# Kernel tuning notes

Measured on AMD Instinct MI355X. Metric: run time of the kernel, lower is better.

Reference implementation:

```python
import jax, jax.numpy as jnp
from jax import lax
import numpy as np

D_MODEL = 1024
BATCH = 8
SEQ = 4096
DEPTH = 2
DEC_BATCH = 2
DEC_SEQ = 8192

GRID_W = 64
HEAD_DIM = 64
RW_HEADS = D_MODEL // 256
AT_HEADS = D_MODEL // 128
AT_KV_HEADS = AT_HEADS // 4
AT_GROUP = AT_HEADS // AT_KV_HEADS
ML_HEADS = D_MODEL // 256
RW_W = RW_HEADS * HEAD_DIM
AT_W = AT_HEADS * HEAD_DIM
AT_KV_W = AT_KV_HEADS * HEAD_DIM
ML_W = ML_HEADS * HEAD_DIM
MIX_W = RW_W + AT_W + ML_W
DECAY_LORA = 64
AAA_LORA = 64
GATE_LORA = 128
D_FF = 4 * D_MODEL
Q_BLOCK = 128
ML_CHUNK = 64
ROPE_THETA = 10000.0
NORM_EPS = 1e-6
RW_LN_EPS = 64e-5
RW_COLS = 3 * RW_W + 2 * DECAY_LORA + 2 * AAA_LORA + GATE_LORA
AT_COLS = AT_W + 2 * AT_KV_W
ML_COLS = 4 * ML_W + 4 * ML_HEADS
N_IN = RW_COLS + AT_COLS + ML_COLS


def split_cols(t, sizes):
    idx = np.cumsum(sizes)[:-1].tolist()
    return jnp.split(t, idx, axis=-1)


def rmsnorm(x, g):
    xf = x.astype(jnp.float32)
    y = xf * lax.rsqrt(jnp.mean(xf * xf, axis=-1, keepdims=True) + NORM_EPS)
    return (y * g.astype(jnp.float32)).astype(x.dtype)


def neighbours(y):
    prev = jnp.pad(y[:, :-1], ((0, 0), (1, 0), (0, 0)))
    nxt = jnp.pad(y[:, 1:], ((0, 0), (0, 1), (0, 0)))
    return prev, nxt


def flip_t(t):
    return jnp.flip(t, axis=1)


def rwkv_scan(r, w, k, v, kk, a):
    B, S, H, N = r.shape
    xs = tuple(jnp.moveaxis(t, 1, 0) for t in (r, w, k, v, kk, a))

    def step(st, inp):
        rt, wt, kt, vt, kkt, at = inp
        sa = jnp.einsum('bhij,bhj->bhi', st, -kkt)
        st = st * wt[:, :, None, :] + sa[..., None] * (kkt * at)[:, :, None, :] + vt[..., None] * kt[:, :, None, :]
        yt = jnp.einsum('bhij,bhj->bhi', st, rt)
        return st, yt

    s0 = jnp.zeros((B, H, N, N), jnp.float32)
    _, ys = lax.scan(step, s0, xs)
    return jnp.moveaxis(ys, 0, 1)


def rwkv_mixer(cols, w0, w2, a0, a2, g2, k_k, k_a, r_k, ln_w, ln_b):
    B, S, _ = cols.shape
    r, k, v, wd, ad, gd = split_cols(cols, [RW_W, RW_W, RW_W, 2 * DECAY_LORA, 2 * AAA_LORA, GATE_LORA])
    heads = lambda t: t.reshape(B, S, RW_HEADS, HEAD_DIM)
    kk = heads(k * k_k)
    kk = kk / jnp.maximum(jnp.sqrt(jnp.sum(kk * kk, axis=-1, keepdims=True)), 1e-12)
    g = jax.nn.sigmoid(gd) @ g2
    rh, vh = heads(r), heads(v)
    wkv = 0.0
    bonus = 0.0
    for d in range(2):
        wl = jnp.tanh(wd[..., d * DECAY_LORA:(d + 1) * DECAY_LORA]) @ w2[d]
        decay = jnp.exp(-jnp.exp(-jax.nn.softplus(-(w0[d] + wl)) - 0.5))
        a = jax.nn.sigmoid(a0[d] + ad[..., d * AAA_LORA:(d + 1) * AAA_LORA] @ a2[d])
        kd = heads(k * (1.0 + (a - 1.0) * k_a))
        seq_in = (rh, heads(decay), kd, vh, kk, heads(a))
        if d == 0:
            y_d = rwkv_scan(*seq_in)
        else:
            y_d = flip_t(rwkv_scan(*[flip_t(t) for t in seq_in]))
        wkv = wkv + y_d
        bonus = bonus + jnp.sum(rh * kd * r_k, axis=-1, keepdims=True) * vh
    mu = jnp.mean(wkv, axis=-1, keepdims=True)
    var = jnp.mean(jnp.square(wkv - mu), axis=-1, keepdims=True)
    y = ((wkv - mu) * lax.rsqrt(var + RW_LN_EPS)).reshape(B, S, RW_W) * ln_w + ln_b
    return (y + bonus.reshape(B, S, RW_W)) * g


def rope_tables(seq_len):
    rows = seq_len // GRID_W
    row_idx, col_idx = jnp.meshgrid(jnp.arange(rows), jnp.arange(GRID_W), indexing='ij')
    row = row_idx.reshape(-1).astype(jnp.float32)
    col = col_idx.reshape(-1).astype(jnp.float32)
    n_freq = HEAD_DIM // 4
    inv = ROPE_THETA ** (-jnp.arange(n_freq, dtype=jnp.float32) / n_freq)
    ang_r = row[:, None] * inv
    ang_c = col[:, None] * inv
    ang = jnp.concatenate([ang_r, ang_r, ang_c, ang_c], axis=-1)
    return jnp.cos(ang), jnp.sin(ang)


def rotate_halves(x):
    n_freq = HEAD_DIM // 4
    xs = x.reshape(x.shape[:-1] + (2, 2, n_freq))
    rot = jnp.stack([-xs[..., 1, :], xs[..., 0, :]], axis=-2)
    return rot.reshape(x.shape)


def attention_mixer(cols, q_norm, k_norm, cos, sin):
    B, S, _ = cols.shape
    q, k, v = split_cols(cols, [AT_W, AT_KV_W, AT_KV_W])
    q = rmsnorm(q.reshape(B, S, AT_KV_HEADS, AT_GROUP, HEAD_DIM), q_norm)
    k = rmsnorm(k.reshape(B, S, AT_KV_HEADS, HEAD_DIM), k_norm)
    v = v.reshape(B, S, AT_KV_HEADS, HEAD_DIM)
    q = q * cos[None, :, None, None, :] + rotate_halves(q) * sin[None, :, None, None, :]
    k = k * cos[None, :, None, :] + rotate_halves(k) * sin[None, :, None, :]
    q = q * (HEAD_DIM ** -0.5)
    nq = S // Q_BLOCK
    qb = q.reshape(B, nq, Q_BLOCK, AT_KV_HEADS, AT_GROUP, HEAD_DIM).transpose(1, 0, 2, 3, 4, 5)

    def one_block(q_blk):
        s = jnp.einsum('bqhgd,bkhd->bhgqk', q_blk, k)
        p = jax.nn.softmax(s.astype(jnp.float32), axis=-1)
        return jnp.einsum('bhgqk,bkhd->bqhgd', p, v)

    o = lax.map(one_block, qb)
    return o.transpose(1, 0, 2, 3, 4, 5).reshape(B, S, AT_W)


def mlstm_chunked(q, k, v, ig, lf):
    B, S, H, Dh = q.shape
    L = ML_CHUNK
    nc = S // L
    to_c = lambda t: t.reshape(B, nc, L, H, Dh).transpose(0, 3, 1, 2, 4)
    to_g = lambda t: t.reshape(B, nc, L, H).transpose(0, 3, 1, 2)
    q, k, v = to_c(q), to_c(k), to_c(v)
    ig, lf = to_g(ig), to_g(lf)
    b = jnp.cumsum(lf, axis=-1)
    bL = b[..., -1]
    g = bL[..., None] - b + ig
    mg = jnp.max(g, axis=-1)
    wgt = jnp.exp(g - mg[..., None])
    Kc = jnp.einsum('bhcl,bhcld,bhcle->bhcde', wgt, v, k)
    Nc = jnp.einsum('bhcl,bhcle->bhce', wgt, k)

    def step(carry, inp):
        C, n, m = carry
        bl, mgc, kc, ncc = inp
        m_new = jnp.maximum(bl + m, mgc)
        a1 = jnp.exp(bl + m - m_new)
        a2 = jnp.exp(mgc - m_new)
        C_new = a1[..., None, None] * C + a2[..., None, None] * kc
        n_new = a1[..., None] * n + a2[..., None] * ncc
        return (C_new, n_new, m_new), (C, n, m)

    xs = (jnp.moveaxis(bL, 2, 0), jnp.moveaxis(mg, 2, 0), jnp.moveaxis(Kc, 2, 0), jnp.moveaxis(Nc, 2, 0))
    init = (jnp.zeros((B, H, Dh, Dh), jnp.float32), jnp.zeros((B, H, Dh), jnp.float32), jnp.zeros((B, H), jnp.float32))
    _, (Cp, Np, Mp) = lax.scan(step, init, xs)
    Cp = jnp.moveaxis(Cp, 0, 2)
    Np = jnp.moveaxis(Np, 0, 2)
    Mp = jnp.moveaxis(Mp, 0, 2)
    lower = jnp.tril(jnp.ones((L, L), dtype=bool))
    Dm = jnp.where(lower, b[..., :, None] - b[..., None, :] + ig[..., None, :], -jnp.inf)
    inter = b + Mp[..., None]
    m_t = jnp.maximum(jnp.max(Dm, axis=-1), inter)
    P = jnp.exp(Dm - m_t[..., None]) * jnp.einsum('bhctd,bhcsd->bhcts', q, k)
    sc = jnp.exp(inter - m_t)
    num = jnp.einsum('bhcts,bhcsd->bhctd', P, v) + sc[..., None] * jnp.einsum('bhcde,bhcte->bhctd', Cp, q)
    den = jnp.sum(P, axis=-1) + sc * jnp.einsum('bhce,bhcte->bhct', Np, q)
    h = num / jnp.maximum(jnp.abs(den), jnp.exp(-m_t))[..., None]
    return h.transpose(0, 2, 3, 1, 4).reshape(B, S, H, Dh)


def mlstm_mixer(cols, conv_w, i_bias, f_bias, norm_w):
    B, S, _ = cols.shape
    qk, v, o, ig, fg = split_cols(cols, [2 * ML_W, ML_W, ML_W, 2 * ML_HEADS, 2 * ML_HEADS])
    prev, nxt = neighbours(qk)
    qk = jax.nn.silu(conv_w[0] * prev + conv_w[1] * qk + conv_w[2] * nxt)
    q, k = split_cols(qk, [ML_W, ML_W])
    heads = lambda t: t.reshape(B, S, ML_HEADS, HEAD_DIM)
    q, k, v = heads(q), heads(k) * (HEAD_DIM ** -0.5), heads(v)
    h = 0.0
    for d in range(2):
        ig_d = ig[..., d * ML_HEADS:(d + 1) * ML_HEADS] + i_bias[d]
        lf_d = jax.nn.log_sigmoid(fg[..., d * ML_HEADS:(d + 1) * ML_HEADS] + f_bias[d])
        if d == 0:
            h = h + mlstm_chunked(q, k, v, ig_d, lf_d)
        else:
            h = h + flip_t(mlstm_chunked(flip_t(q), flip_t(k), flip_t(v), flip_t(ig_d), flip_t(lf_d)))
    h = rmsnorm(h, norm_w.reshape(ML_HEADS, HEAD_DIM)).reshape(B, S, ML_W)
    return jax.nn.sigmoid(o) * h


def trunk(x, P):
    S = x.shape[1]
    cos, sin = rope_tables(S)
    for l in range(DEPTH):
        xin = rmsnorm(x, P['norm1_g'][l])
        proj = (xin @ P['w_in'][l]).astype(jnp.float32)
        rw, at, ml = split_cols(proj, [RW_COLS, AT_COLS, ML_COLS])
        prev, nxt = neighbours(rw)
        rw = rw + (0.5 * (prev + nxt) - rw) * P['rw_mu'][l]
        y_rw = rwkv_mixer(rw, P['rw_w0'][l], P['rw_w2'][l], P['rw_a0'][l], P['rw_a2'][l], P['rw_g2'][l],
                          P['rw_kk'][l], P['rw_ka'][l], P['rw_rk'][l], P['rw_lnw'][l], P['rw_lnb'][l])
        y_at = attention_mixer(at, P['at_qn'][l], P['at_kn'][l], cos, sin)
        y_ml = mlstm_mixer(ml, P['ml_conv'][l], P['ml_ib'][l], P['ml_fb'][l], P['ml_nw'][l])
        mix = jnp.concatenate([y_rw, y_at, y_ml], axis=-1).astype(x.dtype)
        h = x + mix @ P['w_out'][l]
        hn = rmsnorm(h, P['norm2_g'][l])
        x = h + jnp.square(jax.nn.relu(hn @ P['mlp_w1'][l])) @ P['mlp_w2'][l]
    return rmsnorm(x, P['final_g'])


def setup_inputs(seed: int = 0) -> dict:
    key = jax.random.key(seed)
    ks = jax.random.split(key, 32)
    f32 = jnp.float32
    nrm = lambda k, shape, s: jax.random.normal(k, shape, f32) * s
    gain = lambda k, shape: 1.0 + 0.02 * jax.random.normal(k, shape, f32)
    f_bias = jnp.broadcast_to(jnp.linspace(3.0, 6.0, ML_HEADS, dtype=f32), (DEPTH, 2, ML_HEADS))
    return {
        "x_prompt": jax.random.normal(ks[0], (BATCH, SEQ, D_MODEL), f32),
        "x_sample": jax.random.normal(ks[1], (DEC_BATCH, DEC_SEQ, D_MODEL), f32),
        "norm1_g": gain(ks[2], (DEPTH, D_MODEL)),
        "w_in": nrm(ks[3], (DEPTH, D_MODEL, N_IN), D_MODEL ** -0.5),
        "rw_mu": jax.random.uniform(ks[4], (DEPTH, RW_COLS), f32),
        "rw_w0": nrm(ks[5], (DEPTH, 2, RW_W), 1.0) + 0.5,
        "rw_w2": nrm(ks[6], (DEPTH, 2, DECAY_LORA, RW_W), 0.3 * DECAY_LORA ** -0.5),
        "rw_a0": nrm(ks[7], (DEPTH, 2, RW_W), 0.1),
        "rw_a2": nrm(ks[8], (DEPTH, 2, AAA_LORA, RW_W), 0.3 * AAA_LORA ** -0.5),
# ... rest of the reference not shown
```

## Files before the change

### kernel.hip

```cpp
#include <hip/hip_runtime.h>
#include <hip/hip_cooperative_groups.h>
#include <cstdio>
#include <cstdint>
namespace cg = cooperative_groups;
namespace pg8 {
#define PG8_LAS __attribute__((address_space(3)))
typedef unsigned short bf16_t;
typedef short bf16x8 __attribute__((ext_vector_type(8)));
typedef float f32x4 __attribute__((ext_vector_type(4)));
typedef unsigned u32x4 __attribute__((ext_vector_type(4)));
constexpr int BM = 256, BK = 64, HALF = 128, HTB = HALF * BK * 2  , STAGE_BYTES = 8 * HTB, NXCD = 8, WGM = 8;

__host__ __device__ __forceinline__ int lds_byte(int r, int c) { const int st = (r >> 4) * 2 + (c >> 5), rr = r & 15, cc = c & 31, ob = rr * 64 + cc * 2; return st * 1024 + (ob ^ (((ob >> 9) & 1) << 5)); }
__host__ __device__ __forceinline__ void stage_rc(int b, int& R, int& C) { const int st = b / 1024, sb = b % 1024, swz = sb ^ (((sb >> 9) & 1) << 5); R = (st >> 1) * 16 + swz / 64; C = (st & 1) * 32 + (swz % 64) / 2; }
__host__ __device__ __forceinline__ int perm32(int rho) { const int n = rho >> 4, i = rho & 15; return 8 * (i >> 2) + 4 * n + (i & 3); }

struct Unit { int pm, pn; };
struct Gemm { const bf16_t* A; const bf16_t* Bt; int M, N, K; };

struct StaticOrder {
    int nM, nN, nwg, G, c;
    __host__ __device__ void init(int M, int N, int G_, int c_) { nM = M / BM; nN = N / BM; nwg = nM * nN; G = G_; c = c_; }
    __host__ __device__ bool next(int i, Unit& u) const {
        const long L = (long)i * G + c; if (L >= nwg) return false;
// ... 554 lines not shown
            if (gi < 3) { LAS float* dst = (gi == 0) ? XR : (gi == 1) ? XKD : XV; *(LAS f32x4*)(dst + t * 64 + c4) = x; } \
            else if (gi == 3) { \
                _Pragma("unroll") for (int j = 0; j < 4; ++j) { const float e = __expf(2.f * x[j]); x[j] = 1.f - 2.f * frcp(e + 1.f); } \
                u32x2 w; w.x = cvtpk(x[0], x[1]); w.y = cvtpk(x[2], x[3]); *(LAS u32x2*)(XWD + t * 72 + c4) = w; } \
            else { u32x2 w; w.x = cvtpk(x[0], x[1]); w.y = cvtpk(x[2], x[3]); *(LAS u32x2*)(XAD + t * 72 + c4) = w; } }
DI void rwkv_job(const KP& p, int l, int job, LAS unsigned char* lds, int tid) {
    int seq, h, dir, rpart; constexpr int nrows = 32;
    { int j = job; if (j < 32) { seq = 8 + (j >> 4); } else { j -= 32; seq = j >> 4; } h = (j >> 2) & 3; dir = (j >> 1) & 1; rpart = j & 1; }
    int start, len; seq_info(seq, start, len);
    const bf16_t* proj = (const bf16_t*)(p.ws + WS_R);
    bf16_t* mix = (bf16_t*)(p.ws + WS_X1);
    bf16_t* yb = (bf16_t*)(p.ws + WS_YB);
    float* cdot = (float*)(p.ws + WS_CDOT);
    const float* mu = p.in[4] + l * 1152;
    const int wave = tid >> 6, lane = tid & 63, r32 = lane & 31, hh = lane >> 5;
    LAS bf16_t* XWD = (LAS bf16_t*)(lds + RW_XWD); LAS bf16_t* XAD = (LAS bf16_t*)(lds + RW_XAD);
    LAS bf16_t* W2T = (LAS bf16_t*)(lds + RW_W2T); LAS bf16_t* A2T = (LAS bf16_t*)(lds + RW_A2T);
    { const float* w2 = p.in[6] + (size_t)((l * 2 + dir) * 64) * 256 + h * 64; const float* a2 = p.in[8] + (size_t)((l * 2 + dir) * 64) * 256 + h * 64;
#pragma unroll
      for (int i = 0; i < 8; ++i) { const int idx = tid + NTHR * i; const int mm = idx >> 6, c = idx & 63; W2T[c * 72 + mm] = f2bf(w2[mm * 256 + c]); A2T[c * 72 + mm] = f2bf(a2[mm * 256 + c]); } }
    const int nch = len >> 5;
    __syncthreads();
    if (tid < 256) {
        const int srow = tid >> 3, sj = (tid & 7) * 8;
        f32x4 Sa = {0.f, 0.f, 0.f, 0.f}, Sb = {0.f, 0.f, 0.f, 0.f};
        RW_BAR(); RW_BAR(); RW_BAR();
#define RW_LD(dst, arr, tt) const f32x4 dst##a = *(const LAS f32x4*)((arr) + (tt) * 64 + sj), dst##b = *(const LAS f32x4*)((arr) + (tt) * 64 + sj + 4)
        for (int ch = 0; ch < nch; ++ch) {
            LAS unsigned char* B = lds + (ch & 1) * RW_BUF;
            LAS float* XR = (LAS float*)(B + RW_XR); LAS float* XKD = (LAS float*)(B + RW_XKD); LAS float* XV = (LAS float*)(B + RW_XV);
            LAS float* WLW = (LAS float*)(B + RW_WLW); LAS float* ALB = (LAS float*)(B + RW_ALB); LAS float* KKN = (LAS float*)(B + RW_KKN);
            LAS float* YO = (LAS float*)(lds + RW_YO + (ch & 1) * 4096);
            f32x4 wa = *(const LAS f32x4*)(WLW + sj), wb = *(const LAS f32x4*)(WLW + sj + 4), ka = *(const LAS f32x4*)(KKN + sj), kb = *(const LAS f32x4*)(KKN + sj + 4);
            f32x4 ba = *(const LAS f32x4*)(ALB + sj), bb = *(const LAS f32x4*)(ALB + sj + 4), da = *(const LAS f32x4*)(XKD + sj), db = *(const LAS f32x4*)(XKD + sj + 4);
            f32x4 ra = *(const LAS f32x4*)(XR + sj), rb = *(const LAS f32x4*)(XR + sj + 4);
            float v = XV[rpart * 32 + srow];
#pragma unroll 8
            for (int t = 0; t < 32; ++t) {
                const int tn = (t < 31) ? t + 1 : 31;
                RW_LD(wn, WLW, tn); RW_LD(kn, KKN, tn); RW_LD(bn, ALB, tn); RW_LD(dn, XKD, tn); RW_LD(rn_, XR, tn);
                const float vn = XV[tn * 64 + rpart * 32 + srow];
                const f32x4 pa = Sa * ka + Sb * kb;
                float sa = (pa[0] + pa[1]) + (pa[2] + pa[3]);
                sa = -red8(sa);
                Sa = Sa * wa + sa * ba + v * da;
                Sb = Sb * wb + sa * bb + v * db;
                const f32x4 py = Sa * ra + Sb * rb;
                float y = (py[0] + py[1]) + (py[2] + py[3]);
                y = red8(y);
                YO[t * 32 + srow] = y;
                wa = wna; wb = wnb; ka = kna; kb = knb; ba = bna; bb = bnb; da = dna; db = dnb; ra = rn_a; rb = rn_b; v = vn;
                if (t == 19 || t == 23) RW_BAR();
            }
            RW_BAR();
        }
    } else {
        const int ptid = tid - 256;
        const int cli = ptid & 15, cc4 = cli * 4;
        const f32x4 w0v = *(const f32x4*)(p.in[5] + (l * 2 + dir) * 256 + h * 64 + cc4);
        const f32x4 a0v = *(const f32x4*)(p.in[7] + (l * 2 + dir) * 256 + h * 64 + cc4);
        const f32x4 kkw = *(const f32x4*)(p.in[10] + l * 256 + h * 64 + cc4);
        const f32x4 kaw = *(const f32x4*)(p.in[11] + l * 256 + h * 64 + cc4);
        const f32x4 rkw = *(const f32x4*)(p.in[12] + l * 256 + h * 64 + cc4);
        u32x2 rc[10], rp_[10], rn[10];
        const bf16_t* bq[10];
        const long bstep = dir ? -(long)32 * NPROJ : (long)32 * NPROJ;
#define RW_BQ(i_) { const int pt = ptid; RW_DECODE(i_) const int pos = dir ? (len - 1 - t) : t; bq[i_] = proj + (size_t)(start + pos) * NPROJ + col; }
        RW_BQ(0) RW_BQ(1) RW_BQ(2) RW_BQ(3) RW_BQ(4) RW_BQ(5) RW_BQ(6) RW_BQ(7) RW_BQ(8) RW_BQ(9)
        f32x4 mureg[5];
        { const int c4 = (ptid & 15) * 4;
          mureg[0] = *(const f32x4*)(mu + C_R + h * 64 + c4); mureg[1] = *(const f32x4*)(mu + C_K + h * 64 + c4); mureg[2] = *(const f32x4*)(mu + C_V + h * 64 + c4);
          mureg[3] = *(const f32x4*)(mu + C_WD + dir * 64 + c4); mureg[4] = *(const f32x4*)(mu + C_AD + dir * 64 + c4); }
        { int pt = ptid; RW_ISSUE(0); }
        for (int ch = -1; ch < nch; ++ch) {
            int pt = ptid; asm volatile("" : "+v"(pt));
            if (ch >= 1) {
                const int pc = ch - 1;
                LAS float* YO = (LAS float*)(lds + RW_YO + (pc & 1) * 4096); LAS float* CD = (LAS float*)(lds + RW_CD + (pc & 1) * 128);
                const int t = ptid >> 3, c4 = (ptid & 7) * 4;
                const int n = pc * 32 + t; const int pos = dir ? (len - 1 - n) : n; const int tok = start + pos;
                const f32x4 yv = *(const LAS f32x4*)(YO + t * 32 + c4);
                u32x2 w; w.x = cvtpk(yv[0], yv[1]); w.y = cvtpk(yv[2], yv[3]);
                if (c4 < nrows) { if (dir) *(u32x2*)(yb + (size_t)tok * 256 + h * 64 + rpart * nrows + c4) = w; else *(u32x2*)(mix + (size_t)tok * DM + h * 64 + rpart * nrows + c4) = w; }
                if (rpart == 0 && ptid < 32) { const int n2 = pc * 32 + ptid; const int pos2 = dir ? (len - 1 - n2) : n2; cdot[((size_t)(start + pos2) * 4 + h) * 2 + dir] = CD[ptid]; }
            }
            const int nc = ch + 1;
            const bool build = nc < nch;
            LAS unsigned char* B = lds + (nc & 1) * RW_BUF;
            LAS float* XR = (LAS float*)(B + RW_XR); LAS float* XKD = (LAS float*)(B + RW_XKD); LAS float* XV = (LAS float*)(B + RW_XV);
            LAS float* WLW = (LAS float*)(B + RW_WLW); LAS float* ALB = (LAS float*)(B + RW_ALB); LAS float* KKN = (LAS float*)(B + RW_KKN);
            LAS float* CDn = (LAS float*)(lds + RW_CD + (nc & 1) * 128);
            if (build) {
                RW_CONV1(0) RW_CONV1(1) RW_CONV1(2) RW_CONV1(3) RW_CONV1(4) RW_CONV1(5) RW_CONV1(6) RW_CONV1(7) RW_CONV1(8) RW_CONV1(9)
                if (nc + 1 < nch - 1) RW_ISSUE_MID(); else if (nc + 1 < nch) RW_ISSUE(nc + 1);
            }
            RW_BAR();
            if (build) {
                const int mat = (wave - 4) >> 1, nb = (wave - 4) & 1;
                LAS bf16_t* Xs = mat ? XAD : XWD; LAS bf16_t* Ws = mat ? A2T : W2T;
                f32x16 acc = zero16();
#pragma unroll
                for (int ks = 0; ks < 4; ++ks) {
                    const bf16x8 a = *(const LAS bf16x8*)(Xs + r32 * 72 + ks * 16 + hh * 8);
                    const bf16x8 bb = *(const LAS bf16x8*)(Ws + (nb * 32 + r32) * 72 + ks * 16 + hh * 8);
                    acc = MFMA32(a, bb, acc);
                }
                LAS float* dst = mat ? ALB : WLW;
#pragma unroll
                for (int i = 0; i < 16; ++i) dst[crow(i, hh) * 64 + nb * 32 + r32] = acc[i];
            }
            RW_BAR();
            if (build) {
#pragma unroll
                for (int it = 0; it < 2; ++it) {
                    const int ct = (ptid >> 4) + 16 * it;
                    const f32x4 wl = *(const LAS f32x4*)(WLW + ct * 64 + cc4), al = *(const LAS f32x4*)(ALB + ct * 64 + cc4);
                    const f32x4 k4 = *(const LAS f32x4*)(XKD + ct * 64 + cc4), r4 = *(const LAS f32x4*)(XR + ct * 64 + cc4);
                    f32x4 w, a, kkr, kd;
                    float ssq = 0.f, cd = 0.f;
#pragma unroll
                    for (int j = 0; j < 4; ++j) {
                        const float sg = sigmoidf_(w0v[j] + wl[j]);
                        w[j] = __expf(-0.6065306597126334f * sg);
                        a[j] = sigmoidf_(a0v[j] + al[j]);
                        kkr[j] = k4[j] * kkw[j]; ssq += kkr[j] * kkr[j];
                        kd[j] = k4[j] * (1.f + (a[j] - 1.f) * kaw[j]);
                        cd += r4[j] * kd[j] * rkw[j];
                    }
                    ssq = red16(ssq); cd = red16(cd);
                    const float inv = __builtin_amdgcn_rsqf(fmaxf(ssq, 1e-24f));
                    f32x4 kkn, bv;
#pragma unroll
                    for (int j = 0; j < 4; ++j) { kkn[j] = kkr[j] * inv; bv[j] = kkn[j] * a[j]; }
                    *(LAS f32x4*)(WLW + ct * 64 + cc4) = w; *(LAS f32x4*)(ALB + ct * 64 + cc4) = bv; *(LAS f32x4*)(KKN + ct * 64 + cc4) = kkn; *(LAS f32x4*)(XKD + ct * 64 + cc4) = kd;
                    if (cli == 0) CDn[ct] = cd;
                }
            }
            RW_BAR();
        }
        {
            const int pc = nch - 1;
            LAS float* YO = (LAS float*)(lds + RW_YO + (pc & 1) * 4096); LAS float* CD = (LAS float*)(lds + RW_CD + (pc & 1) * 128);
            const int t = ptid >> 3, c4 = (ptid & 7) * 4;
            const int n = pc * 32 + t; const int pos = dir ? (len - 1 - n) : n; const int tok = start + pos;
            const f32x4 yv = *(const LAS f32x4*)(YO + t * 32 + c4);
            u32x2 w; w.x = cvtpk(yv[0], yv[1]); w.y = cvtpk(yv[2], yv[3]);
            if (c4 < nrows) { if (dir) *(u32x2*)(yb + (size_t)tok * 256 + h * 64 + rpart * nrows + c4) = w; else *(u32x2*)(mix + (size_t)tok * DM + h * 64 + rpart * nrows + c4) = w; }
            if (rpart == 0 && ptid < 32) { const int n2 = pc * 32 + ptid; const int pos2 = dir ? (len - 1 - n2) : n2; cdot[((size_t)(start + pos2) * 4 + h) * 2 + dir] = CD[ptid]; }
        }
    }
    __syncthreads();
}

constexpr int ML_QS = 0, ML_KS = 9216, ML_KT = 18432, ML_VT = 27648, ML_VWT = 36864, ML_PS = 46080, ML_CB = 55296, ML_WGT = 64512, ML_RR = 64768, ML_MROW = 65024,
              ML_SC = 65280, ML_EMT = 65536, ML_DENI = 65792, ML_NS = 66048, ML_A12 = 66304;
DI void mlstm_job(const KP& p, int l, int job, LAS unsigned char* lds, int tid) {
    int seq, hm, dir; seq_of_job(job, seq, hm, dir);
    int start, len; seq_info(seq, start, len);
    const bf16_t* proj = (const bf16_t*)(p.ws + WS_R);
    bf16_t* mix = (bf16_t*)(p.ws + WS_X1);
    bf16_t* hbp = (bf16_t*)(p.ws + WS_HBP);
    const float* cw = p.in[17] + l * 3 * 512;
    const float ibv = p.in[18][(l * 2 + dir) * 4 + hm], fbv = p.in[19][(l * 2 + dir) * 4 + hm];
    const int wave = tid >> 6, lane = tid & 63, r32 = lane & 31, hh = lane >> 5;
    LAS bf16_t* Qs = (LAS bf16_t*)(lds + ML_QS); LAS bf16_t* Ks = (LAS bf16_t*)(lds + ML_KS); LAS bf16_t* KT = (LAS bf16_t*)(lds + ML_KT);
    LAS bf16_t* VT = (LAS bf16_t*)(lds + ML_VT); LAS bf16_t* VWT = (LAS bf16_t*)(lds + ML_VWT); LAS bf16_t* Ps = (LAS bf16_t*)(lds + ML_PS); LAS bf16_t* CB = (LAS bf16_t*)(lds + ML_CB);
    LAS float* WGT = (LAS float*)(lds + ML_WGT); LAS float* RR = (LAS float*)(lds + ML_RR); LAS float* MROW = (LAS float*)(lds + ML_MROW); LAS float* SC = (LAS float*)(lds + ML_SC);
    LAS float* EMT = (LAS float*)(lds + ML_EMT); LAS float* DENI = (LAS float*)(lds + ML_DENI); LAS float* NS = (LAS float*)(lds + ML_NS); LAS float* A12 = (LAS float*)(lds + ML_A12);
    for (int i = tid; i < 64 * 72; i += NTHR) CB[i] = 0;
    if (tid < 64) NS[tid] = 0.f;
    f32x16 Creg = zero16();
    float Mst = 0.f;
    __syncthreads();
    const int nch = len >> 6;
    const int ll = tid >> 3, e8 = (tid & 7) * 8;
    for (int ch = 0; ch < nch; ++ch) {
        {
            const int n = ch * 64 + ll; const int pos = dir ? (len - 1 - n) : n; const int tok = start + pos;
#pragma unroll
            for (int which = 0; which < 2; ++which) {
                const int col = (which ? C_MK : C_MQ) + hm * 64 + e8; const int cwc = (which ? 256 : 0) + hm * 64 + e8;
                const bf16_t* bp = proj + (size_t)tok * NPROJ + col;
                const u32x4 cu = *(const u32x4*)bp; u32x4 pv = {0u, 0u, 0u, 0u}, nv = {0u, 0u, 0u, 0u};
                if (pos > 0) pv = *(const u32x4*)(bp - NPROJ);
                if (pos < len - 1) nv = *(const u32x4*)(bp + NPROJ);
                float o[8];
#pragma unroll
                for (int j = 0; j < 4; ++j) {
                    const f32x2 c0 = *(const f32x2*)(cw + cwc + 2 * j), c1 = *(const f32x2*)(cw + 512 + cwc + 2 * j), c2 = *(const f32x2*)(cw + 1024 + cwc + 2 * j);
                    const float v0 = c0.x * bflo(pv[j]) + c1.x * bflo(cu[j]) + c2.x * bflo(nv[j]);
                    const float v1 = c0.y * bfhi(pv[j]) + c1.y * bfhi(cu[j]) + c2.y * bfhi(nv[j]);
                    o[2 * j] = v0 * sigmoidf_(v0); o[2 * j + 1] = v1 * sigmoidf_(v1);
                }
                if (which) {
#pragma unroll
                    for (int j = 0; j < 8; ++j) o[j] *= 0.125f;
                }
                u32x4 w; w.x = cvtpk(o[0], o[1]); w.y = cvtpk(o[2], o[3]); w.z = cvtpk(o[4], o[5]); w.w = cvtpk(o[6], o[7]);
                if (!which) *(LAS u32x4*)(Qs + ll * 72 + e8) = w;
                else { *(LAS u32x4*)(Ks + ll * 72 + e8) = w;
#pragma unroll
                    for (int j = 0; j < 4; ++j) { KT[(e8 + 2 * j) * 72 + ll] = (bf16_t)(w[j] & 0xffffu); KT[(e8 + 2 * j + 1) * 72 + ll] = (bf16_t)(w[j] >> 16); } }
            }
        }
        if (wave == 0) {
            const int n = ch * 64 + lane; const int pos = dir ? (len - 1 - n) : n; const int tok = start + pos;
            const float igv = bf2f(proj[(size_t)tok * NPROJ + C_IG + dir * 4 + hm]) + ibv;
            const float fgv = bf2f(proj[(size_t)tok * NPROJ + C_FG + dir * 4 + hm]) + fbv;
            const float lf = (fgv > 0.f) ? -log1pf(__expf(-fgv)) : (fgv - log1pf(__expf(fgv)));
            float b = lf;
#pragma unroll
            for (int o = 1; o < 64; o <<= 1) { const float t2 = __shfl_up(b, o); if (lane >= o) b += t2; }
            const float bL = __shfl(b, 63);
            const float g = bL - b + igv;
            float mg = g;
#pragma unroll
            for (int o = 32; o >= 1; o >>= 1) mg = fmaxf(mg, __shfl_xor(mg, o));
            const float wgt = __expf(g - mg);
            const float r = igv - b;
            float cm = r;
#pragma unroll
            for (int o = 1; o < 64; o <<= 1) { const float t2 = __shfl_up(cm, o); if (lane >= o) cm = fmaxf(cm, t2); }
            const float mrow = fmaxf(cm, Mst);
            WGT[lane] = wgt; RR[lane] = r; MROW[lane] = mrow; SC[lane] = __expf(Mst - mrow); EMT[lane] = __expf(-(b + mrow));
            const float Mnew = fmaxf(bL + Mst, mg);
            if (lane == 0) { A12[0] = __expf(bL + Mst - Mnew); A12[1] = __expf(mg - Mnew); }
            Mst = Mnew;
        }
        __syncthreads();
        {
            const int n = ch * 64 + ll; const int pos = dir ? (len - 1 - n) : n; const int tok = start + pos;
            const u32x4 vv = *(const u32x4*)(proj + (size_t)tok * NPROJ + C_MV + hm * 64 + e8);
            const float wg = WGT[ll];
#pragma unroll
            for (int j = 0; j < 4; ++j) {
                VT[(e8 + 2 * j) * 72 + ll] = (bf16_t)(vv[j] & 0xffffu); VT[(e8 + 2 * j + 1) * 72 + ll] = (bf16_t)(vv[j] >> 16);
                const unsigned pw = cvtpk(bflo(vv[j]) * wg, bfhi(vv[j]) * wg);
                VWT[(e8 + 2 * j) * 72 + ll] = (bf16_t)(pw & 0xffffu); VWT[(e8 + 2 * j + 1) * 72 + ll] = (bf16_t)(pw >> 16);
            }
        }
        __syncthreads();
        if (wave < 4) {
            const int tb = wave >> 1, sb = wave & 1;
            f32x16 acc = zero16();
#pragma unroll
            for (int ks = 0; ks < 4; ++ks) {
                const bf16x8 a = *(const LAS bf16x8*)(Qs + (tb * 32 + r32) * 72 + ks * 16 + hh * 8);
                const bf16x8 b = *(const LAS bf16x8*)(Ks + (sb * 32 + r32) * 72 + ks * 16 + hh * 8);
                acc = MFMA32(a, b, acc);
            }
            const int s = sb * 32 + r32; const float rs_ = RR[s];
#pragma unroll
            for (int i = 0; i < 16; ++i) { const int t = tb * 32 + crow(i, hh); const float pvv = (s <= t) ? __expf(rs_ - MROW[t]) * acc[i] : 0.f; Ps[t * 72 + s] = f2bf(pvv); }
        } else {
            const int db = (wave - 4) >> 1, eb = (wave - 4) & 1;
            f32x16 kc = zero16();
#pragma unroll
            for (int ks = 0; ks < 4; ++ks) {
                const bf16x8 a = *(const LAS bf16x8*)(VWT + (db * 32 + r32) * 72 + ks * 16 + hh * 8);
                const bf16x8 b = *(const LAS bf16x8*)(KT + (eb * 32 + r32) * 72 + ks * 16 + hh * 8);
                kc = MFMA32(a, b, kc);
            }
            const float a1 = A12[0], a2 = A12[1];
#pragma unroll
            for (int i = 0; i < 16; ++i) Creg[i] = a1 * Creg[i] + a2 * kc[i];
        }
        __syncthreads();
        f32x16 acc = zero16();
        float ncv = 0.f;
        if (wave < 4) {
            const int tb = wave >> 1, db = wave & 1;
#pragma unroll
            for (int ks = 0; ks < 4; ++ks) {
                const bf16x8 a = *(const LAS bf16x8*)(Qs + (tb * 32 + r32) * 72 + ks * 16 + hh * 8);
                const bf16x8 b = *(const LAS bf16x8*)(CB + (db * 32 + r32) * 72 + ks * 16 + hh * 8);
                acc = MFMA32(a, b, acc);
            }
#pragma unroll
            for (int i = 0; i < 16; ++i) acc[i] *= SC[tb * 32 + crow(i, hh)];
#pragma unroll
            for (int ks = 0; ks < 4; ++ks) {
                const bf16x8 a = *(const LAS bf16x8*)(Ps + (tb * 32 + r32) * 72 + ks * 16 + hh * 8);
                const bf16x8 b = *(const LAS bf16x8*)(VT + (db * 32 + r32) * 72 + ks * 16 + hh * 8);
                acc = MFMA32(a, b, acc);
            }
        } else if (wave == 4) {
            float rsum = 0.f, qn = 0.f;
            for (int e = 0; e < 64; ++e) { rsum += bf2f(Ps[lane * 72 + e]); qn += bf2f(Qs[lane * 72 + e]) * NS[e]; }
            const float den = rsum + SC[lane] * qn;
            DENI[lane] = 1.f / fmaxf(fabsf(den), EMT[lane]);
        } else if (wave == 5) {
            for (int s = 0; s < 64; ++s) ncv += WGT[s] * bf2f(KT[lane * 72 + s]);
        }
        __syncthreads();
        if (wave < 4) {
            const int tb = wave >> 1, db = wave & 1;
#pragma unroll
            for (int i = 0; i < 16; ++i) {
                const int t = tb * 32 + crow(i, hh); const int n = ch * 64 + t; const int pos = dir ? (len - 1 - n) : n; const int tok = start + pos;
                const bf16_t o = f2bf(acc[i] * DENI[t]);
                if (dir) hbp[(size_t)tok * 256 + hm * 64 + db * 32 + r32] = o; else mix[(size_t)tok * DM + 768 + hm * 64 + db * 32 + r32] = o;
            }
        } else {
            const int db = (wave - 4) >> 1, eb = (wave - 4) & 1;
#pragma unroll
            for (int i = 0; i < 16; ++i) CB[(db * 32 + crow(i, hh)) * 72 + eb * 32 + r32] = f2bf(Creg[i]);
            if (wave == 5) NS[lane] = A12[0] * NS[lane] + A12[1] * ncv;
        }
        __syncthreads();
    }
}

DI void mixers_phase(const KP& p, int l, int cidx, LAS unsigned char* lds, int tid, int G, int bid) {
    unsigned* cnt = (unsigned*)(p.ws + WS_CNT) + cidx;
    LAS int* slot = (LAS int*)(lds + SLOT_OFF);
    for (;;) {
        if (tid == 0) *slot = (int)atomicAdd(cnt, 1u);
        __syncthreads();
        const int item = *slot;
        __syncthreads();
        if (item >= 240 + 1536) {
            if (l != 0 || item >= 240 + 1536 + 1344) break;
            const int t0 = 768 + (item - 1776) * 4;
            for (int q = 0; q < 4; ++q) convert_tile(p, t0 + q, (LAS float*)lds, tid);
            continue;
        }
        int kind, jb;
        if (item < 32) { kind = 0; jb = item; } else if (item < 48) { kind = 1; jb = item - 32; } else if (item < 176) { kind = 0; jb = item - 48 + 32; }
        else if (item < 240) { kind = 1; jb = item - 176 + 16; } else { kind = 2; jb = item - 240; }
        int t2 = tid; asm volatile("" : "+v"(t2));
#ifndef REP_R
#define REP_R 1
#endif
#ifndef REP_M
#define REP_M 1
#endif
#ifndef REP_T
#define REP_T 1
#endif
        if (kind == 0) { rwkv_job(p, l, jb, lds, t2); }
        else if (kind == 1) { for (int rep = 0; rep < REP_M; ++rep) { mlstm_job(p, l, jb, lds, t2); __syncthreads(); } }
        else { for (int rep = 0; rep < REP_T; ++rep) { attn_unit(p, l, jb, lds, t2); __syncthreads(); } }
        __syncthreads();
    }
}

constexpr int PO_G2T = 0, PO_AS = 69632, PO_GO = 87040;
DI void post_phase(const KP& p, int l, LAS unsigned char* lds, int tid, int G, int bid) {
    const bf16_t* proj = (const bf16_t*)(p.ws + WS_R);
    bf16_t* mix = (bf16_t*)(p.ws + WS_X1);
    const bf16_t* yb = (const bf16_t*)(p.ws + WS_YB);
    const bf16_t* hbp = (const bf16_t*)(p.ws + WS_HBP);
    const float* cdot = (const float*)(p.ws + WS_CDOT);
    const float* mu = p.in[4] + l * 1152;
    const float* lnw = p.in[13] + l * 256; const float* lnb = p.in[14] + l * 256; const float* nw = p.in[20] + l * 256;
    LAS bf16_t* G2T = (LAS bf16_t*)(lds + PO_G2T); LAS bf16_t* AS = (LAS bf16_t*)(lds + PO_AS); LAS bf16_t* GO = (LAS bf16_t*)(lds + PO_GO);
    const int wave = tid >> 6, lane = tid & 63, r32 = lane & 31, hh = lane >> 5;
    { const float* g2 = p.in[9] + (size_t)l * 128 * 256;
      for (int i = 0; i < 64; ++i) { const int idx = tid + NTHR * i; const int mm = idx >> 8, c = idx & 255; G2T[c * 136 + mm] = f2bf(g2[idx]); } }
    __syncthreads();
    for (int unit = bid; unit < T / 64; unit += G) {
        const int tok0 = unit * 64;
        int len; const int st = tok_seq_start(tok0, len);
#pragma unroll
        for (int i = 0; i < 4; ++i) {
            const int q = tid + NTHR * i; const int t = q >> 5, c4 = (q & 31) * 4; const int tok = tok0 + t; const int pos = tok - st;
            const bf16_t* bp = proj + (size_t)tok * NPROJ + C_GD + c4;
            const u32x2 cu = *(const u32x2*)bp; u32x2 pv = {0u, 0u}, nv = {0u, 0u};
            if (pos > 0) pv = *(const u32x2*)(bp - NPROJ);
            if (pos < len - 1) nv = *(const u32x2*)(bp + NPROJ);
            const f32x4 m4 = *(const f32x4*)(mu + C_GD + c4);
            float x[4] = {bflo(cu.x), bfhi(cu.x), bflo(cu.y), bfhi(cu.y)};
            const float pn[4] = {bflo(pv.x) + bflo(nv.x), bfhi(pv.x) + bfhi(nv.x), bflo(pv.y) + bflo(nv.y), bfhi(pv.y) + bfhi(nv.y)};
#pragma unroll
            for (int j = 0; j < 4; ++j) x[j] = sigmoidf_(x[j] + (0.5f * pn[j] - x[j]) * m4[j]);
            u32x2 w; w.x = cvtpk(x[0], x[1]); w.y = cvtpk(x[2], x[3]); *(LAS u32x2*)(AS + t * 136 + c4) = w;
        }
        __syncthreads();
        {
            const int hd = wave & 3, tb = wave >> 2;
            f32x16 a0 = zero16(), a1 = zero16();
#pragma unroll
            for (int ks = 0; ks < 8; ++ks) {
                const bf16x8 a = *(const LAS bf16x8*)(AS + (tb * 32 + r32) * 136 + ks * 16 + hh * 8);
                const bf16x8 b0 = *(const LAS bf16x8*)(G2T + (hd * 64 + r32) * 136 + ks * 16 + hh * 8);
                const bf16x8 b1 = *(const LAS bf16x8*)(G2T + (hd * 64 + 32 + r32) * 136 + ks * 16 + hh * 8);
                a0 = MFMA32(a, b0, a0); a1 = MFMA32(a, b1, a1);
            }
#pragma unroll
            for (int i = 0; i < 16; ++i) { const int t = tb * 32 + crow(i, hh); GO[t * 264 + hd * 64 + r32] = f2bf(a0[i]); GO[t * 264 + hd * 64 + 32 + r32] = f2bf(a1[i]); }
        }
        __syncthreads();
#pragma unroll 1
        for (int it = 0; it < 8; ++it) {
            const int task = tid + NTHR * it; const int grp = task >> 4, li = task & 15; const int t = grp >> 2, hd = grp & 3; const int c4 = li * 4;
            const int tok = tok0 + t; const int pos = tok - st;
            {
                const u32x2 yf = *(const u32x2*)(mix + (size_t)tok * DM + hd * 64 + c4), ybv = *(const u32x2*)(yb + (size_t)tok * 256 + hd * 64 + c4);
                float x[4] = {bflo(yf.x) + bflo(ybv.x), bfhi(yf.x) + bfhi(ybv.x), bflo(yf.y) + bflo(ybv.y), bfhi(yf.y) + bfhi(ybv.y)};
                const float mean = red16(x[0] + x[1] + x[2] + x[3]) * (1.f / 64.f);
                float vs = 0.f;
#pragma unroll
                for (int j = 0; j < 4; ++j) { x[j] -= mean; vs += x[j] * x[j]; }
                const float rstd = rsqrtf(red16(vs) * (1.f / 64.f) + 64e-5f);
                const bf16_t* bp = proj + (size_t)tok * NPROJ + C_V + hd * 64 + c4;
                const u32x2 cu = *(const u32x2*)bp; u32x2 pv = {0u, 0u}, nv = {0u, 0u};
                if (pos > 0) pv = *(const u32x2*)(bp - NPROJ);
                if (pos < len - 1) nv = *(const u32x2*)(bp + NPROJ);
                const f32x4 m4 = *(const f32x4*)(mu + C_V + hd * 64 + c4);
                float v[4] = {bflo(cu.x), bfhi(cu.x), bflo(cu.y), bfhi(cu.y)};
                const float pn[4] = {bflo(pv.x) + bflo(nv.x), bfhi(pv.x) + bfhi(nv.x), bflo(pv.y) + bflo(nv.y), bfhi(pv.y) + bfhi(nv.y)};
                const f32x2 cdv = *(const f32x2*)(cdot + ((size_t)tok * 4 + hd) * 2);
                const float cds = cdv.x + cdv.y;
                const f32x4 lw = *(const f32x4*)(lnw + hd * 64 + c4), lb = *(const f32x4*)(lnb + hd * 64 + c4);
                const u32x2 gv = *(const LAS u32x2*)(GO + t * 264 + hd * 64 + c4);
                const float g[4] = {bflo(gv.x), bfhi(gv.x), bflo(gv.y), bfhi(gv.y)};
                float o[4];
#pragma unroll
                for (int j = 0; j < 4; ++j) { const float vsft = v[j] + (0.5f * pn[j] - v[j]) * m4[j]; o[j] = (x[j] * rstd * lw[j] + lb[j] + cds * vsft) * g[j]; }
                u32x2 w; w.x = cvtpk(o[0], o[1]); w.y = cvtpk(o[2], o[3]); *(u32x2*)(mix + (size_t)tok * DM + hd * 64 + c4) = w;
            }
            {
                const u32x2 hf = *(const u32x2*)(mix + (size_t)tok * DM + 768 + hd * 64 + c4), hb = *(const u32x2*)(hbp + (size_t)tok * 256 + hd * 64 + c4);
                const float x[4] = {bflo(hf.x) + bflo(hb.x), bfhi(hf.x) + bfhi(hb.x), bflo(hf.y) + bflo(hb.y), bfhi(hf.y) + bfhi(hb.y)};
                const float ms = red16(x[0] * x[0] + x[1] * x[1] + x[2] * x[2] + x[3] * x[3]) * (1.f / 64.f);
                const float rinv = rsqrtf(ms + 1e-6f);
                const u32x2 ov = *(const u32x2*)(proj + (size_t)tok * NPROJ + C_MO + hd * 64 + c4);
                const float og[4] = {bflo(ov.x), bfhi(ov.x), bflo(ov.y), bfhi(ov.y)};
                const f32x4 nwv = *(const f32x4*)(nw + hd * 64 + c4);
                float o[4];
#pragma unroll
                for (int j = 0; j < 4; ++j) o[j] = sigmoidf_(og[j]) * x[j] * rinv * nwv[j];
                u32x2 w; w.x = cvtpk(o[0], o[1]); w.y = cvtpk(o[2], o[3]); *(u32x2*)(mix + (size_t)tok * DM + 768 + hd * 64 + c4) = w;
            }
        }
        __syncthreads();
    }
}

DI void final_phase(const KP& p, int tid, int G, int bid) {
    const float* ss = (const float*)(p.ws + WS_SS) + 4 * T;
    const float* g = p.in[25];
    const int wave = tid >> 6, lane = tid & 63;
    f32x4 gv[4];
#pragma unroll
    for (int j = 0; j < 4; ++j) gv[j] = *(const f32x4*)(g + (j * 64 + lane) * 4);
    for (int row = (bid * 8 + wave) * 4; row < T; row += G * 8 * 4) {
        f32x4 v[4][4]; float rs[4];
#pragma unroll
        for (int r = 0; r < 4; ++r) {
            rs[r] = rsqrtf(ss[row + r] * (1.f / 1024.f) + 1e-6f);
#pragma unroll
            for (int j = 0; j < 4; ++j) v[r][j] = *(const f32x4*)(p.out + (size_t)(row + r) * DM + (j * 64 + lane) * 4);
        }
#pragma unroll
        for (int r = 0; r < 4; ++r)
#pragma unroll
            for (int j = 0; j < 4; ++j) *(f32x4*)(p.out + (size_t)(row + r) * DM + (j * 64 + lane) * 4) = v[r][j] * rs[r] * gv[j];
    }
}

__global__ void __launch_bounds__(NTHR, 2) fwd_kernel(KP p) {
    extern __shared__ __attribute__((aligned(16))) unsigned char lds_raw[];
    LAS unsigned char* lds = (LAS unsigned char*)lds_raw;
    cg::grid_group grid = cg::this_grid();
    int tid = threadIdx.x; const int G = gridDim.x, bid = blockIdx.x;
#define LAUNDER() asm volatile("" : "+v"(tid))
    float* ss = (float*)(p.ws + WS_SS);
    bf16_t* X1 = (bf16_t*)(p.ws + WS_X1);
    bf16_t* PROJ = (bf16_t*)(p.ws + WS_R);
    bf16_t* HB = (bf16_t*)(p.ws + WS_R);
    bf16_t* HID = (bf16_t*)(p.ws + WS_HID);

        LAUNDER();
    volatile LAS unsigned* bst = (volatile LAS unsigned*)(lds + SLOT_OFF + 16);
    if (tid == 0) { bst[0] = 0u; bst[1] = 0u; }
    __syncthreads();
    const XcdBarrier xbar = xcd_barrier_post((unsigned*)(p.ws + WS_BAR), bst);
#define GSYNC() xcd_barrier(xbar)
    p0_phase(p, lds, tid, G, bid);
    grid.sync();
#ifdef PROBE_SYNC20
    for (int i = 0; i < 20; ++i) GSYNC();
#endif
#ifdef PROBE_P0X2
    LAUNDER(); p0_phase(p, lds, tid, G, bid);
    GSYNC();
#endif
#ifdef PROBE_SYNC10
    for (int i = 0; i < 10; ++i) GSYNC();
#endif
    for (int l = 0; l < 2; ++l) {
        {
// ... 70 lines not shown
```

Baseline: 6.144 ms.

## Add whole-head RWKV job variant for prompt sequences, shrinking work-item count

```diff
diff --git a/kernel.hip b/kernel.hip
--- a/kernel.hip
+++ b/kernel.hip
@@ -730,6 +730,135 @@
     __syncthreads();
 }
 
+constexpr int PJ_XR = 0, PJ_XK = 8192, PJ_XV = 16384, PJ_WL = 24576, PJ_AL = 32768, PJ_KK = 40960, PJ_XWD = 49152, PJ_XAD = 53760, PJ_W2T = 58368, PJ_A2T = 67584, PJ_YO = 76800, PJ_CD = 84992;
+#define PJ_DECODE(i_) const int t = tid >> 4, c4 = (tid & 15) * 4; constexpr int gi = (i_); \
+            const int col = (gi == 0) ? C_R + h * 64 + c4 : (gi == 1) ? C_K + h * 64 + c4 : (gi == 2) ? C_V + h * 64 + c4 : (gi == 3) ? C_WD + dir * 64 + c4 : C_AD + dir * 64 + c4;
+#define PJ_ISSUE1(chx, i_) { const int t = tid >> 4; \
+            const int n = (chx) * 32 + t; const int pos = dir ? (len - 1 - n) : n; \
+            const bf16_t* bp = bq[i_]; bq[i_] = bp + bstep; \
+            rc[i_] = *(const u32x2*)bp; rp_[i_] = (u32x2){0u, 0u}; rn[i_] = (u32x2){0u, 0u}; \
+            if (pos > 0) rp_[i_] = *(const u32x2*)(bp - NPROJ); \
+            if (pos < len - 1) rn[i_] = *(const u32x2*)(bp + NPROJ); }
+#define PJ_ISSUE(chx) do { PJ_ISSUE1(chx, 0) PJ_ISSUE1(chx, 1) PJ_ISSUE1(chx, 2) PJ_ISSUE1(chx, 3) PJ_ISSUE1(chx, 4) } while (0)
+#define PJ_ISSUEM1(i_) { const bf16_t* bp = bq[i_]; bq[i_] = bp + bstep; rc[i_] = *(const u32x2*)bp; rp_[i_] = *(const u32x2*)(bp - NPROJ); rn[i_] = *(const u32x2*)(bp + NPROJ); }
+#define PJ_ISSUE_MID() do { PJ_ISSUEM1(0) PJ_ISSUEM1(1) PJ_ISSUEM1(2) PJ_ISSUEM1(3) PJ_ISSUEM1(4) } while (0)
+#define PJ_BQ(i_) { PJ_DECODE(i_) const int pos = dir ? (len - 1 - t) : t; bq[i_] = proj + (size_t)(start + pos) * NPROJ + col; }
+#define PJ_CONV1(i_) { PJ_DECODE(i_) \
+            const f32x4 m4 = *(const f32x4*)(mu + col); \
+            f32x4 x = {bflo(rc[i_].x), bfhi(rc[i_].x), bflo(rc[i_].y), bfhi(rc[i_].y)}; \
+            const f32x4 pn = {bflo(rp_[i_].x) + bflo(rn[i_].x), bfhi(rp_[i_].x) + bfhi(rn[i_].x), bflo(rp_[i_].y) + bflo(rn[i_].y), bfhi(rp_[i_].y) + bfhi(rn[i_].y)}; \
+            x = x + (0.5f * pn - x) * m4; \
+            if (gi < 3) { LAS float* dst = (gi == 0) ? XR : (gi == 1) ? XK : XV; *(LAS f32x4*)(dst + t * 64 + c4) = x; } \
+            else if (gi == 3) { \
+                _Pragma("unroll") for (int j = 0; j < 4; ++j) { const float e = __expf(2.f * x[j]); x[j] = 1.f - 2.f * frcp(e + 1.f); } \
+                u32x2 w; w.x = cvtpk(x[0], x[1]); w.y = cvtpk(x[2], x[3]); *(LAS u32x2*)(XWD + t * 72 + c4) = w; } \
+            else { u32x2 w; w.x = cvtpk(x[0], x[1]); w.y = cvtpk(x[2], x[3]); *(LAS u32x2*)(XAD + t * 72 + c4) = w; } }
+DI void rwkv_job_p(const KP& p, int l, int job, LAS unsigned char* lds, int tid) {
+    const int seq = job >> 3, h = (job >> 1) & 3, dir = job & 1;
+    int start, len; seq_info(seq, start, len);
+    const bf16_t* proj = (const bf16_t*)(p.ws + WS_R);
+    bf16_t* mix = (bf16_t*)(p.ws + WS_X1);
+    bf16_t* yb = (bf16_t*)(p.ws + WS_YB);
+    float* cdot = (float*)(p.ws + WS_CDOT);
+    const float* mu = p.in[4] + l * 1152;
+    const int wave = tid >> 6, lane = tid & 63, r32 = lane & 31, hh = lane >> 5;
+    LAS float* XR = (LAS float*)(lds + PJ_XR); LAS float* XK = (LAS float*)(lds + PJ_XK); LAS float* XV = (LAS float*)(lds + PJ_XV);
+    LAS float* WL = (LAS float*)(lds + PJ_WL); LAS float* AL = (LAS float*)(lds + PJ_AL); LAS float* KK = (LAS float*)(lds + PJ_KK);
+    LAS bf16_t* XWD = (LAS bf16_t*)(lds + PJ_XWD); LAS bf16_t* XAD = (LAS bf16_t*)(lds + PJ_XAD); LAS bf16_t* W2T = (LAS bf16_t*)(lds + PJ_W2T); LAS bf16_t* A2T = (LAS bf16_t*)(lds + PJ_A2T);
+    LAS float* CD = (LAS float*)(lds + PJ_CD); LAS float* YO = (LAS float*)(lds + PJ_YO);
+    { const float* w2 = p.in[6] + (size_t)((l * 2 + dir) * 64) * 256 + h * 64; const float* a2 = p.in[8] + (size_t)((l * 2 + dir) * 64) * 256 + h * 64;
+#pragma unroll
+      for (int i = 0; i < 8; ++i) { const int idx = tid + NTHR * i; const int mm = idx >> 6, c = idx & 63; W2T[c * 72 + mm] = f2bf(w2[mm * 256 + c]); A2T[c * 72 + mm] = f2bf(a2[mm * 256 + c]); } }
+    const int ct = tid >> 4, cli = tid & 15, cc4 = cli * 4;
+    const f32x4 w0v = *(const f32x4*)(p.in[5] + (l * 2 + dir) * 256 + h * 64 + cc4);
+    const f32x4 a0v = *(const f32x4*)(p.in[7] + (l * 2 + dir) * 256 + h * 64 + cc4);
+    const f32x4 kkw = *(const f32x4*)(p.in[10] + l * 256 + h * 64 + cc4);
+    const f32x4 kaw = *(const f32x4*)(p.in[11] + l * 256 + h * 64 + cc4);
+    const f32x4 rkw = *(const f32x4*)(p.in[12] + l * 256 + h * 64 + cc4);
+    const int srow = tid >> 3, sj = (tid & 7) * 8;
+    f32x4 Sa = {0.f, 0.f, 0.f, 0.f}, Sb = {0.f, 0.f, 0.f, 0.f};
+    u32x2 rc[5], rp_[5], rn[5];
+    const bf16_t* bq[5];
+    const long bstep = dir ? -(long)32 * NPROJ : (long)32 * NPROJ;
+    PJ_BQ(0) PJ_BQ(1) PJ_BQ(2) PJ_BQ(3) PJ_BQ(4)
+    const int nch = len >> 5;
+    PJ_ISSUE(0);
+    __syncthreads();
+    for (int ch = 0; ch < nch; ++ch) {
+        PJ_CONV1(0) PJ_CONV1(1) PJ_CONV1(2) PJ_CONV1(3) PJ_CONV1(4)
+        if (ch + 1 < nch - 1) PJ_ISSUE_MID(); else if (ch + 1 < nch) PJ_ISSUE(ch + 1);
+        RW_BAR();
+        if (wave < 4) {
+            const int mat = wave >> 1, nb = wave & 1;
+            LAS bf16_t* Xs = mat ? XAD : XWD; LAS bf16_t* Ws = mat ? A2T : W2T;
+            f32x16 acc = zero16();
+#pragma unroll
+            for (int ks = 0; ks < 4; ++ks) {
+                const bf16x8 a = *(const LAS bf16x8*)(Xs + r32 * 72 + ks * 16 + hh * 8);
+                const bf16x8 b = *(const LAS bf16x8*)(Ws + (nb * 32 + r32) * 72 + ks * 16 + hh * 8);
+                acc = MFMA32(a, b, acc);
+            }
+            LAS float* dst = mat ? AL : WL;
+#pragma unroll
+            for (int i = 0; i < 16; ++i) dst[crow(i, hh) * 64 + nb * 32 + r32] = acc[i];
+        }
+        RW_BAR();
+        {
+            const f32x4 wl = *(const LAS f32x4*)(WL + ct * 64 + cc4), al = *(const LAS f32x4*)(AL + ct * 64 + cc4);
+            const f32x4 k4 = *(const LAS f32x4*)(XK + ct * 64 + cc4), r4 = *(const LAS f32x4*)(XR + ct * 64 + cc4);
+            f32x4 lw, a, kkr, kd;
+            float ssq = 0.f, cd = 0.f;
+#pragma unroll
+            for (int j = 0; j < 4; ++j) {
+                lw[j] = __expf(-0.6065306597126334f * sigmoidf_(w0v[j] + wl[j]));
+                a[j] = sigmoidf_(a0v[j] + al[j]);
+                kkr[j] = k4[j] * kkw[j]; ssq += kkr[j] * kkr[j];
+                kd[j] = k4[j] * (1.f + (a[j] - 1.f) * kaw[j]);
+                cd += r4[j] * kd[j] * rkw[j];
+            }
+            ssq = red16(ssq); cd = red16(cd);
+            const float inv = __builtin_amdgcn_rsqf(fmaxf(ssq, 1e-24f));
+            f32x4 kkn, b;
+#pragma unroll
+            for (int j = 0; j < 4; ++j) { kkn[j] = kkr[j] * inv; b[j] = kkn[j] * a[j]; }
+            *(LAS f32x4*)(WL + ct * 64 + cc4) = lw; *(LAS f32x4*)(AL + ct * 64 + cc4) = b; *(LAS f32x4*)(KK + ct * 64 + cc4) = kkn; *(LAS f32x4*)(XK + ct * 64 + cc4) = kd;
+            if (cli == 0) CD[ct] = cd;
+        }
+        RW_BAR();
+        {
+            f32x4 wa = *(const LAS f32x4*)(WL + sj), wb = *(const LAS f32x4*)(WL + sj + 4), ka = *(const LAS f32x4*)(KK + sj), kb = *(const LAS f32x4*)(KK + sj + 4);
+            f32x4 ba = *(const LAS f32x4*)(AL + sj), bb = *(const LAS f32x4*)(AL + sj + 4), da = *(const LAS f32x4*)(XK + sj), db = *(const LAS f32x4*)(XK + sj + 4);
+            f32x4 ra = *(const LAS f32x4*)(XR + sj), rb = *(const LAS f32x4*)(XR + sj + 4);
+            float v = XV[srow];
+#pragma unroll 8
+            for (int t = 0; t < 32; ++t) {
+                const int tn = (t < 31) ? t + 1 : 31;
+                RW_LD(wn, WL, tn); RW_LD(kn, KK, tn); RW_LD(bn, AL, tn); RW_LD(dn, XK, tn); RW_LD(rn_, XR, tn);
+                const float vn = XV[tn * 64 + srow];
+                const f32x4 pa = Sa * ka + Sb * kb;
+                float sa = (pa[0] + pa[1]) + (pa[2] + pa[3]);
+                sa = -red8(sa);
+                Sa = Sa * wa + sa * ba + v * da;
+                Sb = Sb * wb + sa * bb + v * db;
+                const f32x4 py = Sa * ra + Sb * rb;
+                float y = (py[0] + py[1]) + (py[2] + py[3]);
+                y = red8(y);
+                YO[t * 64 + srow] = y;
+                wa = wna; wb = wnb; ka = kna; kb = knb; ba = bna; bb = bnb; da = dna; db = dnb; ra = rn_a; rb = rn_b; v = vn;
+            }
+        }
+        RW_BAR();
+        {
+            const int n = ch * 32 + ct; const int pos = dir ? (len - 1 - n) : n; const int tok = start + pos;
+            const f32x4 yv = *(const LAS f32x4*)(YO + ct * 64 + cc4);
+            u32x2 w; w.x = cvtpk(yv[0], yv[1]); w.y = cvtpk(yv[2], yv[3]);
+            if (dir) *(u32x2*)(yb + (size_t)tok * 256 + h * 64 + cc4) = w; else *(u32x2*)(mix + (size_t)tok * DM + h * 64 + cc4) = w;
+            if (tid < 32) { const int n2 = ch * 32 + tid; const int pos2 = dir ? (len - 1 - n2) : n2; cdot[((size_t)(start + pos2) * 4 + h) * 2 + dir] = CD[tid]; }
+        }
+    }
+    __syncthreads();
+}
+
 constexpr int ML_QS = 0, ML_KS = 9216, ML_KT = 18432, ML_VT = 27648, ML_VWT = 36864, ML_PS = 46080, ML_CB = 55296, ML_WGT = 64512, ML_RR = 64768, ML_MROW = 65024,
               ML_SC = 65280, ML_EMT = 65536, ML_DENI = 65792, ML_NS = 66048, ML_A12 = 66304;
 DI void mlstm_job(const KP& p, int l, int job, LAS unsigned char* lds, int tid) {
@@ -897,15 +1026,15 @@
         __syncthreads();
         const int item = *slot;
         __syncthreads();
-        if (item >= 240 + 1536) {
-            if (l != 0 || item >= 240 + 1536 + 1344) break;
-            const int t0 = 768 + (item - 1776) * 4;
+        if (item >= 176 + 1536) {
+            if (l != 0 || item >= 176 + 1536 + 1344) break;
+            const int t0 = 768 + (item - 1712) * 4;
             for (int q = 0; q < 4; ++q) convert_tile(p, t0 + q, (LAS float*)lds, tid);
             continue;
         }
         int kind, jb;
-        if (item < 32) { kind = 0; jb = item; } else if (item < 48) { kind = 1; jb = item - 32; } else if (item < 176) { kind = 0; jb = item - 48 + 32; }
-        else if (item < 240) { kind = 1; jb = item - 176 + 16; } else { kind = 2; jb = item - 240; }
+        if (item < 32) { kind = 0; jb = item; } else if (item < 48) { kind = 1; jb = item - 32; } else if (item < 112) { kind = 3; jb = item - 48; }
+        else if (item < 176) { kind = 1; jb = item - 112 + 16; } else { kind = 2; jb = item - 176; }
         int t2 = tid; asm volatile("" : "+v"(t2));
 #ifndef REP_R
 #define REP_R 1
@@ -917,6 +1046,7 @@
 #define REP_T 1
 #endif
         if (kind == 0) { rwkv_job(p, l, jb, lds, t2); }
+        else if (kind == 3) { rwkv_job_p(p, l, jb, lds, t2); }
         else if (kind == 1) { for (int rep = 0; rep < REP_M; ++rep) { mlstm_job(p, l, jb, lds, t2); __syncthreads(); } }
         else { for (int rep = 0; rep < REP_T; ++rep) { attn_unit(p, l, jb, lds, t2); __syncthreads(); } }
         __syncthreads();
```

After: 6.087 ms. No clear change (-0.9%).
